# Optimization experiments

Measured on AMD Instinct MI355X. Metric: run time of the kernel, lower is better.

Reference implementation:

```python
"""One inference step (DEPTH layers) of a hybrid decoder with parallel gated token mixers.

Per layer (sandwich RMSNorm around every sub-layer, Conformer-style macaron FFNs):
  x = x + 0.5 * RMSNorm_post(SwiGLU_1(RMSNorm_pre(x)))
  h = RMSNorm(x); u = h @ W_in  (single combined projection, columns partitioned as
      [A_b | A_c | A_x | B_x | B_gate | gate_A | gate_B])
      branch A (short gated conv): yA = W_outA( A_b * dwconv3( A_c * A_x ) )
      branch B (Griffin recurrent block): yB = W_outB( gelu(B_gate) * RG-LRU( dwconv4(B_x) ) )
      m = (sigmoid(gate_A) * yA + sigmoid(gate_B) * yB) @ W_o
  x = x + RMSNorm_post(m)
  x = x + 0.5 * RMSNorm_post(SwiGLU_2(RMSNorm_pre(x)))
16 learned meta tokens are prepended to every prompt sequence and dropped from y_prompt.

Inputs:
  x_prompt      (BATCH, SEQ, D_MODEL)
  x_sample      (DEC_BATCH, DEC_SEQ, D_MODEL)
  state_conv_a  (DEPTH, DEC_BATCH, CONV_A_W-1, D_CONV)  last rows of A_c*A_x (conv-A input)
  state_conv_b  (DEPTH, DEC_BATCH, CONV_B_W-1, D_RNN)   last rows of B_x (conv-B input)
  state_rglru   (DEPTH, DEC_BATCH, D_RNN)               RG-LRU hidden state
  meta_tokens   (N_META, D_MODEL), then per-layer weights with leading DEPTH axis.
Output tuple:
  (y_prompt (BATCH, SEQ, D_MODEL),
   y_sample (DEC_BATCH, DEC_SEQ, D_MODEL),
   new_conv_a_prompt (DEPTH, BATCH, CONV_A_W-1, D_CONV),
   new_conv_b_prompt (DEPTH, BATCH, CONV_B_W-1, D_RNN),
   new_rglru_prompt  (DEPTH, BATCH, D_RNN),
   new_conv_a_sample (DEPTH, DEC_BATCH, CONV_A_W-1, D_CONV),
   new_conv_b_sample (DEPTH, DEC_BATCH, CONV_B_W-1, D_RNN),
   new_rglru_sample  (DEPTH, DEC_BATCH, D_RNN))
"""
import jax, jax.numpy as jnp
from jax import lax

D_MODEL = 1024
BATCH = 8
SEQ = 2048
DEPTH = 1
DEC_BATCH = 128
DEC_SEQ = 1

N_META = 16
D_CONV = D_MODEL
CONV_A_W = 3
D_RNN = D_MODEL
N_RNN_HEADS = 16
RNN_HEAD_DIM = D_RNN // N_RNN_HEADS
CONV_B_W = 4
RG_C = 8.0
D_FF = 2816
D_IN = 3 * D_CONV + 2 * D_RNN + 2 * D_MODEL
EPS = 1e-6


def _rmsnorm(x, g):
    xf = x.astype(jnp.float32)
    y = xf * lax.rsqrt(jnp.mean(xf * xf, axis=-1, keepdims=True) + EPS) * g.astype(jnp.float32)
    return y.astype(x.dtype)


def _swiglu(x, w_gate, w_up, w_down):
    return (jax.nn.silu(x @ w_gate) * (x @ w_up)) @ w_down


def _causal_dwconv(x, buf, w):
    T = x.shape[1]
    K = w.shape[0]
    xp = jnp.concatenate([buf.astype(x.dtype), x], axis=1)
    y = xp[:, 0:T] * w[0]
    for k in range(1, K):
        y = y + xp[:, k:k + T] * w[k]
    return y, xp[:, xp.shape[1] - (K - 1):]


def _rglru(x, h0, w_r, b_r, w_i, b_i, lam):
    Bsz, T, _ = x.shape
    xh = x.reshape(Bsz, T, N_RNN_HEADS, RNN_HEAD_DIM)
    r = jax.nn.sigmoid((jnp.einsum('bthi,hij->bthj', xh, w_r).reshape(Bsz, T, D_RNN) + b_r).astype(jnp.float32))
    i = jax.nn.sigmoid((jnp.einsum('bthi,hij->bthj', xh, w_i).reshape(Bsz, T, D_RNN) + b_i).astype(jnp.float32))
    log_a = -RG_C * r * jax.nn.softplus(-lam.astype(jnp.float32))
    a = jnp.exp(log_a)
    u = jnp.sqrt(-jnp.expm1(2.0 * log_a)) * (i * x.astype(jnp.float32))

    def step(h, au):
        a_t, u_t = au
        h = a_t * h + u_t
        return h, h

    h_last, hs = lax.scan(step, h0, (jnp.swapaxes(a, 0, 1), jnp.swapaxes(u, 0, 1)))
    return jnp.swapaxes(hs, 0, 1).astype(x.dtype), h_last


def _mixer(h, buf_a, buf_b, h0, p):
    u = h @ p['w_in']
    idx = [D_CONV, 2 * D_CONV, 3 * D_CONV, 3 * D_CONV + D_RNN,
           3 * D_CONV + 2 * D_RNN, 3 * D_CONV + 2 * D_RNN + D_MODEL]
    a_b, a_c, a_x, b_x, b_gate, g_a, g_b = jnp.split(u, idx, axis=-1)
    conv_a, new_buf_a = _causal_dwconv(a_c * a_x, buf_a, p['conv_a_w'])
    y_a = (a_b * conv_a) @ p['w_out_a']
    conv_b, new_buf_b = _causal_dwconv(b_x, buf_b, p['conv_b_w'])
    conv_b = conv_b + p['conv_b_b']
    rg, h_last = _rglru(conv_b, h0, p['w_rg_r'], p['b_rg_r'], p['w_rg_i'], p['b_rg_i'], p['rg_lambda'])
    y_b = (jax.nn.gelu(b_gate, approximate=True) * rg) @ p['w_out_b']
    merged = jax.nn.sigmoid(g_a) * y_a + jax.nn.sigmoid(g_b) * y_b
    return merged @ p['w_o'], new_buf_a, new_buf_b, h_last


def _layer(x, buf_a, buf_b, h0, p):
    x = x + 0.5 * _rmsnorm(_swiglu(_rmsnorm(x, p['g_ffn1_pre']), p['w_ffn1_gate'], p['w_ffn1_up'], p['w_ffn1_down']), p['g_ffn1_post'])
    m, nba, nbb, hl = _mixer(_rmsnorm(x, p['g_mix_pre']), buf_a, buf_b, h0, p)
    x = x + _rmsnorm(m, p['g_mix_post'])
    x = x + 0.5 * _rmsnorm(_swiglu(_rmsnorm(x, p['g_ffn2_pre']), p['w_ffn2_gate'], p['w_ffn2_up'], p['w_ffn2_down']), p['g_ffn2_post'])
    return x, nba, nbb, hl


def setup_inputs(seed: int = 0) -> dict:
    key = jax.random.key(seed)
    ks = iter(jax.random.split(key, 40))
    f32 = jnp.float32

    def nrm(shape, scale):
        return jax.random.normal(next(ks), shape, f32) * scale

    def gain(shape):
        return 1.0 + 0.05 * jax.random.normal(next(ks), shape, f32)

    L = DEPTH
    ac = jax.random.uniform(next(ks), (L, D_RNN), f32, 0.9, 0.999)
    a0 = ac ** (1.0 / RG_C)
    lam = jnp.log(a0) - jnp.log1p(-a0)
    return {
        'x_prompt': nrm((BATCH, SEQ, D_MODEL), 1.0),
        'x_sample': nrm((DEC_BATCH, DEC_SEQ, D_MODEL), 1.0),
        'state_conv_a': nrm((L, DEC_BATCH, CONV_A_W - 1, D_CONV), 1.0),
        'state_conv_b': nrm((L, DEC_BATCH, CONV_B_W - 1, D_RNN), 1.0),
        'state_rglru': nrm((L, DEC_BATCH, D_RNN), 0.5),
        'meta_tokens': nrm((N_META, D_MODEL), 1.0),
        'g_ffn1_pre': gain((L, D_MODEL)),
        'g_ffn1_post': gain((L, D_MODEL)),
        'w_ffn1_gate': nrm((L, D_MODEL, D_FF), D_MODEL ** -0.5),
        'w_ffn1_up': nrm((L, D_MODEL, D_FF), D_MODEL ** -0.5),
        'w_ffn1_down': nrm((L, D_FF, D_MODEL), D_FF ** -0.5),
        'g_mix_pre': gain((L, D_MODEL)),
        'g_mix_post': gain((L, D_MODEL)),
        'w_in': nrm((L, D_MODEL, D_IN), D_MODEL ** -0.5),
        'conv_a_w': nrm((L, CONV_A_W, D_CONV), CONV_A_W ** -0.5),
        'w_out_a': nrm((L, D_CONV, D_MODEL), D_CONV ** -0.5),
        'conv_b_w': nrm((L, CONV_B_W, D_RNN), CONV_B_W ** -0.5),
        'conv_b_b': nrm((L, D_RNN), 0.02),
        'w_rg_r': nrm((L, N_RNN_HEADS, RNN_HEAD_DIM, RNN_HEAD_DIM), RNN_HEAD_DIM ** -0.5),
        'b_rg_r': nrm((L, D_RNN), 0.02),
        'w_rg_i': nrm((L, N_RNN_HEADS, RNN_HEAD_DIM, RNN_HEAD_DIM), RNN_HEAD_DIM ** -0.5),
        'b_rg_i': nrm((L, D_RNN), 0.02),
        'rg_lambda': lam,
        'w_out_b': nrm((L, D_RNN, D_MODEL), D_RNN ** -0.5),
        'w_o': nrm((L, D_MODEL, D_MODEL), D_MODEL ** -0.5),
        'g_ffn2_pre': gain((L, D_MODEL)),
        'g_ffn2_post': gain((L, D_MODEL)),
        'w_ffn2_gate': nrm((L, D_MODEL, D_FF), D_MODEL ** -0.5),
        'w_ffn2_up': nrm((L, D_MODEL, D_FF), D_MODEL ** -0.5),
        'w_ffn2_down': nrm((L, D_FF, D_MODEL), D_FF ** -0.5),
    }


def reference(x_prompt, x_sample, state_conv_a, state_conv_b, state_rglru, meta_tokens,
              g_ffn1_pre, g_ffn1_post, w_ffn1_gate, w_ffn1_up, w_ffn1_down,
              g_mix_pre, g_mix_post, w_in, conv_a_w, w_out_a, conv_b_w, conv_b_b,
              w_rg_r, b_rg_r, w_rg_i, b_rg_i, rg_lambda, w_out_b, w_o,
              g_ffn2_pre, g_ffn2_post, w_ffn2_gate, w_ffn2_up, w_ffn2_down):
    Bp = x_prompt.shape[0]
    meta = jnp.broadcast_to(meta_tokens.astype(x_prompt.dtype)[None], (Bp, N_META, D_MODEL))
    xp = jnp.concatenate([meta, x_prompt], axis=1)
    xs = x_sample
    pa, pb, ph, sa, sb, sh = [], [], [], [], [], []
    for l in range(DEPTH):
        p = {
            'g_ffn1_pre': g_ffn1_pre[l], 'g_ffn1_post': g_ffn1_post[l],
            'w_ffn1_gate': w_ffn1_gate[l], 'w_ffn1_up': w_ffn1_up[l], 'w_ffn1_down': w_ffn1_down[l],
            'g_mix_pre': g_mix_pre[l], 'g_mix_post': g_mix_post[l], 'w_in': w_in[l],
            'conv_a_w': conv_a_w[l], 'w_out_a': w_out_a[l], 'conv_b_w': conv_b_w[l], 'conv_b_b': conv_b_b[l],
            'w_rg_r': w_rg_r[l], 'b_rg_r': b_rg_r[l], 'w_rg_i': w_rg_i[l], 'b_rg_i': b_rg_i[l],
            'rg_lambda': rg_lambda[l], 'w_out_b': w_out_b[l], 'w_o': w_o[l],
            'g_ffn2_pre': g_ffn2_pre[l], 'g_ffn2_post': g_ffn2_post[l],
            'w_ffn2_gate': w_ffn2_gate[l], 'w_ffn2_up': w_ffn2_up[l], 'w_ffn2_down': w_ffn2_down[l],
        }
        za = jnp.zeros((Bp, CONV_A_W - 1, D_CONV), xp.dtype)
        zb = jnp.zeros((Bp, CONV_B_W - 1, D_RNN), xp.dtype)
        zh = jnp.zeros((Bp, D_RNN), jnp.float32)
        xp, nba, nbb, nh = _layer(xp, za, zb, zh, p)
        pa.append(nba.astype(state_conv_a.dtype))
        pb.append(nbb.astype(state_conv_b.dtype))
        ph.append(nh.astype(state_rglru.dtype))
        xs, nba, nbb, nh = _layer(xs, state_conv_a[l], state_conv_b[l], state_rglru[l].astype(jnp.float32), p)
        sa.append(nba.astype(state_conv_a.dtype))
        sb.append(nbb.astype(state_conv_b.dtype))
        sh.append(nh.astype(state_rglru.dtype))
    y_prompt = xp[:, N_META:]
    y_sample = xs
    return (y_prompt, y_sample, jnp.stack(pa), jnp.stack(pb), jnp.stack(ph), jnp.stack(sa), jnp.stack(sb), jnp.stack(sh))
```

## Files before the change

### kernel.hip

```cpp
#include <hip/hip_runtime.h>
#include <hip/hip_cooperative_groups.h>
#include <cstdio>
namespace cg = cooperative_groups;

#ifndef REP_MASK
#define REP_MASK 0
#endif
#ifndef SINGLE_LAUNCH
#define SINGLE_LAUNCH 1
#endif

#define LAS __attribute__((address_space(3)))
typedef unsigned short bf16_t;
typedef short bf16x8 __attribute__((ext_vector_type(8)));
typedef float f32x4 __attribute__((ext_vector_type(4)));
typedef unsigned u32x4 __attribute__((ext_vector_type(4)));
typedef unsigned u32x2 __attribute__((ext_vector_type(2)));

constexpr int D = 1024, DFF = 2816, DIN = 7168;
constexpr int NB = 8, SEQ = 2048, NMETA = 16, TP = SEQ + NMETA;
constexpr int MP = NB * TP;
constexpr int NS = 128;
constexpr int M = MP + NS;
constexpr int CHUNK = 48, NCH = TP / CHUNK;
constexpr float EPS = 1e-6f;

constexpr size_t O_YP = 0, O_YS = 16777216, O_CAP = O_YS + 131072, O_CBP = O_CAP + 16384, O_RGP = O_CBP + 24576,
                 O_CAS = O_RGP + 8192, O_CBS = O_CAS + 262144, O_RGS = O_CBS + 393216;

constexpr size_t SLOT = (size_t)M * D;
constexpr size_t SB = SLOT * 2;
constexpr size_t WS_U = 0;
constexpr size_t WS_ACT = 0;
constexpr size_t WS_Y = 3 * SB;
constexpr size_t WS_PY = 4 * SB;
constexpr int MAINR = 64 * 256;
constexpr size_t WS_WGU = 5 * SB;
constexpr size_t WS_WD = WS_WGU + (size_t)5632 * 1024 * 2;
constexpr size_t WS_H = 6 * SB;
constexpr size_t WS_WIN = 7 * SB;
// ... 141 lines not shown
#pragma unroll
                for (int m = 0; m < 4; ++m)
#pragma unroll
                    for (int n = 0; n < 2; ++n) acc[a][b][m][n] = (f32x4){0.f, 0.f, 0.f, 0.f};
        cur = nxt; cA = nA; cB = nB; nt = cur.nk; ++ui;
    }
    PG8_WAIT_V(0);
    if (wr == 0) PG8_BAR;
    PG8_BAR;
#undef PG8_SA
#undef PG8_SB
#undef PG8_STAGE
#undef PG8_LDA
#undef PG8_LDB
#undef PG8_MMA
#undef PG8_WAIT_V
#undef PG8_WAIT_L
#undef PG8_BAR
#undef PG8_SCHED
}

struct EpiBF {
    static constexpr bool PERM = true;
    bf16_t* O; size_t zO; float* P; int nz;
    __device__ __forceinline__ void operator()(const f32x4 (&acc)[2][2][4][2], const Unit& u, int wr, int wc, int fr, int fq) const {
        const int col0 = u.pn * BM + wc * 32 + 8 * fq;
        if (u.part < 0) {
            const int row0 = u.pm * BM + wr * 64 + fr; bf16_t* base = O + (size_t)u.z * zO;
#pragma unroll
            for (int ai = 0; ai < 2; ++ai)
#pragma unroll
                for (int m = 0; m < 4; ++m) { bf16_t* rowp = base + (size_t)(row0 + ai * HALF + m * 16) * D + col0;
#pragma unroll
                    for (int bj = 0; bj < 2; ++bj) { const f32x4 v0 = acc[ai][bj][m][0], v1 = acc[ai][bj][m][1];
                        u32x4 w; w.x = cvt_pk_bf16(v0[0], v0[1]); w.y = cvt_pk_bf16(v0[2], v0[3]); w.z = cvt_pk_bf16(v1[0], v1[1]); w.w = cvt_pk_bf16(v1[2], v1[3]);
                        *(u32x4*)(rowp + bj * HALF) = w; } }
        } else {
            const int row0 = wr * 64 + fr; float* base = P + (size_t)(u.part * nz + u.z) * (BM * D);
#pragma unroll
            for (int ai = 0; ai < 2; ++ai)
#pragma unroll
                for (int m = 0; m < 4; ++m) { float* rowp = base + (size_t)(row0 + ai * HALF + m * 16) * D + col0;
#pragma unroll
                    for (int bj = 0; bj < 2; ++bj) { *(f32x4*)(rowp + bj * HALF) = acc[ai][bj][m][0]; *(f32x4*)(rowp + bj * HALF + 4) = acc[ai][bj][m][1]; } }
        }
    }
};
struct EpiGU {
    static constexpr bool PERM = true;
    bf16_t* O; bool dry;
    __device__ __forceinline__ void operator()(const f32x4 (&acc)[2][2][4][2], const Unit& u, int wr, int wc, int fr, int fq) const {
        if (dry) return;
        const int row0 = u.pm * BM + wr * 64 + fr, col0 = u.pn * HALF + wc * 32 + 8 * fq;
#pragma unroll
        for (int ai = 0; ai < 2; ++ai)
#pragma unroll
            for (int m = 0; m < 4; ++m) { bf16_t* rowp = O + (size_t)(row0 + ai * HALF + m * 16) * DFF + col0;
                float v[8];
#pragma unroll
                for (int n = 0; n < 2; ++n)
#pragma unroll
                    for (int j = 0; j < 4; ++j) { const float gt = acc[ai][0][m][n][j], up = acc[ai][1][m][n][j]; v[n * 4 + j] = gt * sigm(gt) * up; }
                u32x4 w; w.x = cvt_pk_bf16(v[0], v[1]); w.y = cvt_pk_bf16(v[2], v[3]); w.z = cvt_pk_bf16(v[4], v[5]); w.w = cvt_pk_bf16(v[6], v[7]);
                *(u32x4*)rowp = w; }
    }
};
struct EpiIN {
    static constexpr bool PERM = true;
    bf16_t* U;
    __device__ __forceinline__ void operator()(const f32x4 (&acc)[2][2][4][2], const Unit& u, int wr, int wc, int fr, int fq) const {
        const int row0 = u.pm * BM + wr * 64 + fr;
        if (u.pn >= 4 && u.pn < 12) {
            const int col0 = (u.pn - 4) * HALF + wc * 32 + 8 * fq; bf16_t* base = U + 2 * SLOT;
#pragma unroll
            for (int ai = 0; ai < 2; ++ai)
#pragma unroll
                for (int m = 0; m < 4; ++m) { bf16_t* rowp = base + (size_t)(row0 + ai * HALF + m * 16) * D + col0;
                    const f32x4 v0 = acc[ai][0][m][0] * acc[ai][1][m][0], v1 = acc[ai][0][m][1] * acc[ai][1][m][1];
                    u32x4 w; w.x = cvt_pk_bf16(v0[0], v0[1]); w.y = cvt_pk_bf16(v0[2], v0[3]); w.z = cvt_pk_bf16(v1[0], v1[1]); w.w = cvt_pk_bf16(v1[2], v1[3]);
                    *(u32x4*)rowp = w; }
        } else {
            int slot, ct; if (u.pn < 4) { slot = 0; ct = u.pn; } else { const int sg = (u.pn - 12) >> 2; slot = sg == 0 ? 3 : (sg == 1 ? 1 : sg + 2); ct = (u.pn - 12) & 3; }
            const int col0 = ct * BM + wc * 32 + 8 * fq; bf16_t* base = U + (size_t)slot * SLOT;
#pragma unroll
            for (int ai = 0; ai < 2; ++ai)
#pragma unroll
// ... 36 lines not shown
}
__device__ __forceinline__ void conv_load(const ConvE& e, int tid, f32x4& v0, f32x4& v1) {
    const int ntn = e.N >> 6; const int tk = e.t / ntn, tn = e.t - tk * ntn;
    const float* s0 = e.src + (size_t)(tk * 64 + (tid >> 4)) * e.N + tn * 64 + (tid & 15) * 4;
    v0 = *(const f32x4*)s0; v1 = *(const f32x4*)(s0 + (size_t)32 * e.N);
}
__device__ __forceinline__ void conv_emit(const ConvE& e, int tid, const f32x4& v0, const f32x4& v1, LAS float* sl) {
    const int ntn = e.N >> 6; const int tk = e.t / ntn, tn = e.t - tk * ntn; const int k0 = tk * 64, n0 = tn * 64;
    { LAS float* d = sl + (tid >> 4) * 65 + (tid & 15) * 4; d[0] = v0[0]; d[1] = v0[1]; d[2] = v0[2]; d[3] = v0[3]; d += 32 * 65; d[0] = v1[0]; d[1] = v1[1]; d[2] = v1[2]; d[3] = v1[3]; }
    __syncthreads();
    const int n = tid >> 3, ko = (tid & 7) * 8;
    float f[8];
#pragma unroll
    for (int i = 0; i < 8; ++i) f[i] = sl[(ko + i) * 65 + n];
    if (e.gk) {
        const f32x4 g0 = *(const f32x4*)(e.gk + k0 + ko), g1 = *(const f32x4*)(e.gk + k0 + ko + 4);
#pragma unroll
        for (int i = 0; i < 4; ++i) { f[i] *= g0[i]; f[4 + i] *= g1[i]; }
    }
    u32x4 w; w.x = cvt_pk_bf16(f[0], f[1]); w.y = cvt_pk_bf16(f[2], f[3]); w.z = cvt_pk_bf16(f[4], f[5]); w.w = cvt_pk_bf16(f[6], f[7]);
    *(u32x4*)(e.dst + (size_t)conv_map(e.mode, n0 + n) * e.K + k0 + ko) = w;
    __syncthreads();
}
__device__ __forceinline__ void convert_set(const Params& p, int set, LAS unsigned char* lds, int tid, int skip) {
    ConvE e, en; f32x4 v0, v1, n0 = {0.f, 0.f, 0.f, 0.f}, n1 = {0.f, 0.f, 0.f, 0.f};
    if ((int)blockIdx.x < skip) return;
    int T = blockIdx.x - skip; const int stride = gridDim.x - skip;
    bool have = conv_decode(p, set, T, e);
    if (have) conv_load(e, tid, v0, v1);
    while (have) {
        T += stride;
        const bool hn = conv_decode(p, set, T, en);
        if (hn) conv_load(en, tid, n0, n1);
        conv_emit(e, tid, v0, v1, (LAS float*)lds);
        e = en; v0 = n0; v1 = n1; have = hn;
    }
}

__device__ __forceinline__ void norm_phase(const Params& p, int mode, int tid, bool dry, int nsplit) {
    const int lane = tid & 63, gw = blockIdx.x * 8 + (tid >> 6), nw = gridDim.x * 8;
    const float* gpost = mode == 1 ? p.in[7] : (mode == 2 ? p.in[12] : p.in[26]);
    const float cc = mode == 2 ? 1.0f : 0.5f;
    const bf16_t* Yb = (const bf16_t*)(p.ws + WS_Y); const float* PY = (const float*)(p.ws + WS_PY); bf16_t* H = (bf16_t*)(p.ws + WS_H); float* SC = (float*)(p.ws + WS_SC);
    for (int r = gw; r < M; r += nw) {
        f32x4 xv[4];
        if (mode == 0) {
            const float* xin = x0row(p, r);
#pragma unroll
            for (int q = 0; q < 4; ++q) xv[q] = *(const f32x4*)(xin + lane * 4 + 256 * q);
        } else {
            const float sc = SC[r];
#pragma unroll
            for (int q = 0; q < 4; ++q) { const u32x2 w = *(const u32x2*)(H + (size_t)r * D + lane * 4 + 256 * q); xv[q] = (f32x4){bflo(w.x), bfhi(w.x), bflo(w.y), bfhi(w.y)} * sc; }
            f32x4 yv[4]; float ss = 0.f;
            if (r < MAINR) {
#pragma unroll
                for (int q = 0; q < 4; ++q) { const u32x2 w = *(const u32x2*)(Yb + (size_t)r * D + lane * 4 + 256 * q); yv[q] = (f32x4){bflo(w.x), bfhi(w.x), bflo(w.y), bfhi(w.y)}; }
            } else {
#pragma unroll
                for (int q = 0; q < 4; ++q) yv[q] = (f32x4){0.f, 0.f, 0.f, 0.f};
                for (int ks = 0; ks < nsplit; ++ks) {
#pragma unroll
                    for (int q = 0; q < 4; ++q) yv[q] += *(const f32x4*)(PY + ((size_t)ks * 256 + (r - MAINR)) * D + lane * 4 + 256 * q);
                }
            }
#pragma unroll
            for (int q = 0; q < 4; ++q) ss += yv[q][0] * yv[q][0] + yv[q][1] * yv[q][1] + yv[q][2] * yv[q][2] + yv[q][3] * yv[q][3];
            ss = wave_sum(ss, lane);
            const float rs = cc * rsqrtf(ss * (1.0f / D) + EPS);
#pragma unroll
            for (int q = 0; q < 4; ++q) xv[q] += yv[q] * rs * *(const f32x4*)(gpost + lane * 4 + 256 * q);
        }
        if (mode == 3) {
            float* xo;
            if (r >= MP) xo = p.out + O_YS + (size_t)(r - MP) * D;
            else { const int b = r / TP, t = r - b * TP; if (t < NMETA) continue; xo = p.out + O_YP + ((size_t)b * SEQ + (t - NMETA)) * D; }
#pragma unroll
            for (int q = 0; q < 4; ++q) *(f32x4*)(xo + lane * 4 + 256 * q) = xv[q];
        } else {
            float ss = 0.f;
#pragma unroll
            for (int q = 0; q < 4; ++q) ss += xv[q][0] * xv[q][0] + xv[q][1] * xv[q][1] + xv[q][2] * xv[q][2] + xv[q][3] * xv[q][3];
            ss = wave_sum(ss, lane);
            const float ms = ss * (1.0f / D) + EPS; const float rs = rsqrtf(ms);
            if (!dry) {
#pragma unroll
// ... 4 lines not shown
        }
    }
}

constexpr int WL_BYTES = 11264;
__device__ __forceinline__ void scan_item(const Params& p, int b, int j, int h, LAS unsigned char* wl, const LAS unsigned char* wlds, int lane, bool dry) {
    bf16_t* U = (bf16_t*)(p.ws + WS_U);
    const bf16_t* bx = U + 3 * SLOT; bf16_t* bg = U + 1 * SLOT; bf16_t* pp = (bf16_t*)p.out;
    float* summ = (float*)(p.ws + WS_SUMM);
    const int c = h * 64 + lane, fr = lane & 15, fq = lane >> 4;
    const size_t row0 = (size_t)b * TP + (size_t)j * CHUNK;
    const bf16_t* bx0 = bx + row0 * D; bf16_t* bg0 = bg + row0 * D; bf16_t* pp0 = pp + row0 * D;
    const LAS unsigned char* wq = wlds + fr * 144 + fq * 16;
    float brv[4], biv[4], lcv[4];
#pragma unroll
    for (int nt = 0; nt < 4; ++nt) { const int ch = h * 64 + nt * 16 + fr; brv[nt] = p.in[19][ch]; biv[nt] = p.in[21][ch]; lcv[nt] = ((const float*)(p.ws + WS_LC))[ch]; }
    const float w0 = p.in[16][c], w1 = p.in[16][D + c], w2 = p.in[16][2 * D + c], w3 = p.in[16][3 * D + c], cbias = p.in[17][c];
    float xm3 = 0.f, xm2 = 0.f, xm1 = 0.f;
    if (j > 0) { xm3 = bf2f(bx0[-3 * D + c]); xm2 = bf2f(bx0[-2 * D + c]); xm1 = bf2f(bx0[-1 * D + c]); }
    float hh = 0.f, ap = 1.f;
    LAS unsigned short* cbT = (LAS unsigned short*)wl;
    LAS float* xu = (LAS float*)(wl + 2304);
    LAS float* aS = (LAS float*)(wl + 2304 + 4352);
    bf16_t xr[16], gr[16], xn[16];
#pragma unroll
    for (int tt = 0; tt < 16; ++tt) xr[tt] = bx0[tt * D + c];
#pragma unroll
    for (int g = 0; g < 3; ++g) {
        const int r0 = g * 16;
#pragma unroll
        for (int tt = 0; tt < 16; ++tt) gr[tt] = bg0[(r0 + tt) * D + c];
        if (g < 2) {
#pragma unroll
            for (int tt = 0; tt < 16; ++tt) xn[tt] = bx0[(r0 + 16 + tt) * D + c];
        }
#pragma unroll
        for (int tt = 0; tt < 16; ++tt) { const float x = bf2f(xr[tt]); const float cb = w0 * xm3 + w1 * xm2 + w2 * xm1 + w3 * x + cbias; xm3 = xm2; xm2 = xm1; xm1 = x;
            cbT[tt * 72 + lane] = f2bf(cb); xu[tt * 68 + lane] = cb; }
        __builtin_amdgcn_wave_barrier();
        const bf16x8 a0 = *(const LAS bf16x8*)(cbT + fr * 72 + fq * 8), a1 = *(const LAS bf16x8*)(cbT + fr * 72 + 32 + fq * 8);
        f32x4 accR[4], accI[4];
#pragma unroll
        for (int nt = 0; nt < 4; ++nt) {
            const bf16x8 r0w = *(const LAS bf16x8*)(wq + nt * 2304), r1w = *(const LAS bf16x8*)(wq + nt * 2304 + 64);
            const bf16x8 i0w = *(const LAS bf16x8*)(wq + 9216 + nt * 2304), i1w = *(const LAS bf16x8*)(wq + 9216 + nt * 2304 + 64);
            accR[nt] = __builtin_amdgcn_mfma_f32_16x16x32_bf16(a0, r0w, (f32x4){0.f, 0.f, 0.f, 0.f}, 0, 0, 0);
            accR[nt] = __builtin_amdgcn_mfma_f32_16x16x32_bf16(a1, r1w, accR[nt], 0, 0, 0);
            accI[nt] = __builtin_amdgcn_mfma_f32_16x16x32_bf16(a0, i0w, (f32x4){0.f, 0.f, 0.f, 0.f}, 0, 0, 0);
            accI[nt] = __builtin_amdgcn_mfma_f32_16x16x32_bf16(a1, i1w, accI[nt], 0, 0, 0);
        }
#pragma unroll
        for (int nt = 0; nt < 4; ++nt)
#pragma unroll
            for (int i = 0; i < 4; ++i) { const int idx = (fq * 4 + i) * 68 + nt * 16 + fr; const float x = xu[idx];
                const float r = sigm(accR[nt][i] + brv[nt]), ig = sigm(accI[nt][i] + biv[nt]);
                const float la = lcv[nt] * r; const float a = __expf(la);
                const float z2 = 2.0f * la;
                const float m2s = -z2 * (1.0f + z2 * (0.5f + z2 * (0.16666667f + z2 * (0.041666668f + z2 * (0.0083333338f + z2 * 0.0013888889f)))));
                const float m2 = z2 > -0.25f ? m2s : 1.0f - a * a;
                xu[idx] = __builtin_amdgcn_sqrtf(m2) * ig * x; aS[idx] = a; }
        __builtin_amdgcn_wave_barrier();
#pragma unroll
        for (int tt = 0; tt < 16; ++tt) { const float a = aS[tt * 68 + lane], uu = xu[tt * 68 + lane]; hh = a * hh + uu; ap *= a;
            const float gl = gelu_tanh(bf2f(gr[tt]));
            if (!dry) bg0[(r0 + tt) * D + c] = f2bf(gl * hh);
            pp0[(r0 + tt) * D + c] = f2bf(gl * ap); }
        __builtin_amdgcn_wave_barrier();
        if (g < 2) {
#pragma unroll
            for (int tt = 0; tt < 16; ++tt) xr[tt] = xn[tt];
        }
    }
    *(float2*)(summ + (((size_t)b * NCH + j) * D + c) * 2) = make_float2(ap, hh);
    if (j == NCH - 1) { p.out[O_CBP + ((size_t)b * 3 + 0) * D + c] = xm3; p.out[O_CBP + ((size_t)b * 3 + 1) * D + c] = xm2; p.out[O_CBP + ((size_t)b * 3 + 2) * D + c] = xm1; }
}
__device__ __forceinline__ void sample_item(const Params& p, int k, int h, LAS unsigned char* wl, const LAS unsigned char* wlds, int lane) {
    bf16_t* U = (bf16_t*)(p.ws + WS_U);
    const int c = h * 64 + lane, fr = lane & 15, fq = lane >> 4;
    const size_t row0 = (size_t)MP + (size_t)k * 16; const int s0 = k * 16;
    const bf16_t* bx0 = U + 3 * SLOT + row0 * D; bf16_t* bg0 = U + 1 * SLOT + row0 * D;
    const LAS unsigned char* wq = wlds + fr * 144 + fq * 16;
    float brv[4], biv[4], lcv[4];
#pragma unroll
    for (int nt = 0; nt < 4; ++nt) { const int ch = h * 64 + nt * 16 + fr; brv[nt] = p.in[19][ch]; biv[nt] = p.in[21][ch]; lcv[nt] = ((const float*)(p.ws + WS_LC))[ch]; }
    const float w3 = p.in[16][3 * D + c];
    LAS unsigned short* cbT = (LAS unsigned short*)wl;
    LAS float* xu = (LAS float*)(wl + 2304);
    LAS float* aS = (LAS float*)(wl + 2304 + 4352);
    const float* pcb = (const float*)(p.ws + WS_PCB) + (size_t)s0 * D + c;
    {
        bf16_t xr[16]; float pc[16];
#pragma unroll
        for (int tt = 0; tt < 16; ++tt) { xr[tt] = bx0[tt * D + c]; pc[tt] = pcb[tt * D]; }
#pragma unroll
        for (int tt = 0; tt < 16; ++tt) { const float x = bf2f(xr[tt]); const float cb = pc[tt] + w3 * x;
            p.out[O_CBS + ((size_t)(s0 + tt) * 3 + 2) * D + c] = x;
            cbT[tt * 72 + lane] = f2bf(cb); xu[tt * 68 + lane] = cb; }
    }
    __builtin_amdgcn_wave_barrier();
    const bf16x8 a0 = *(const LAS bf16x8*)(cbT + fr * 72 + fq * 8), a1 = *(const LAS bf16x8*)(cbT + fr * 72 + 32 + fq * 8);
    f32x4 accR[4], accI[4];
#pragma unroll
    for (int nt = 0; nt < 4; ++nt) {
        const bf16x8 r0w = *(const LAS bf16x8*)(wq + nt * 2304), r1w = *(const LAS bf16x8*)(wq + nt * 2304 + 64);
        const bf16x8 i0w = *(const LAS bf16x8*)(wq + 9216 + nt * 2304), i1w = *(const LAS bf16x8*)(wq + 9216 + nt * 2304 + 64);
        accR[nt] = __builtin_amdgcn_mfma_f32_16x16x32_bf16(a0, r0w, (f32x4){0.f, 0.f, 0.f, 0.f}, 0, 0, 0);
        accR[nt] = __builtin_amdgcn_mfma_f32_16x16x32_bf16(a1, r1w, accR[nt], 0, 0, 0);
        accI[nt] = __builtin_amdgcn_mfma_f32_16x16x32_bf16(a0, i0w, (f32x4){0.f, 0.f, 0.f, 0.f}, 0, 0, 0);
        accI[nt] = __builtin_amdgcn_mfma_f32_16x16x32_bf16(a1, i1w, accI[nt], 0, 0, 0);
    }
#pragma unroll
    for (int nt = 0; nt < 4; ++nt)
#pragma unroll
        for (int i = 0; i < 4; ++i) { const int idx = (fq * 4 + i) * 68 + nt * 16 + fr; const float x = xu[idx];
            const float r = sigm(accR[nt][i] + brv[nt]), ig = sigm(accI[nt][i] + biv[nt]);
            const float la = lcv[nt] * r; const float a = __expf(la);
            const float z2 = 2.0f * la;
            const float m2s = -z2 * (1.0f + z2 * (0.5f + z2 * (0.16666667f + z2 * (0.041666668f + z2 * (0.0083333338f + z2 * 0.0013888889f)))));
            const float m2 = z2 > -0.25f ? m2s : 1.0f - a * a;
            xu[idx] = __builtin_amdgcn_sqrtf(m2) * ig * x; aS[idx] = a; }
    __builtin_amdgcn_wave_barrier();
    {
        float h0[16]; bf16_t gq[16];
#pragma unroll
        for (int tt = 0; tt < 16; ++tt) { h0[tt] = p.in[4][(size_t)(s0 + tt) * D + c]; gq[tt] = bg0[tt * D + c]; }
#pragma unroll
        for (int tt = 0; tt < 16; ++tt) {
            const float hn = aS[tt * 68 + lane] * h0[tt] + xu[tt * 68 + lane];
            p.out[O_RGS + (size_t)(s0 + tt) * D + c] = hn;
            bg0[tt * D + c] = f2bf(gelu_tanh(bf2f(gq[tt])) * hn);
        }
    }
    __builtin_amdgcn_wave_barrier();
}
__device__ __forceinline__ void scan_phase(const Params& p, LAS unsigned char* lds, int tid, bool dry) {
    const int wid = __builtin_amdgcn_readfirstlane(tid >> 6), lane = tid & 63;
    LAS unsigned char* wl = lds + wid * WL_BYTES;
    LAS unsigned char* wlds = lds + 8 * WL_BYTES;
    const int h = blockIdx.x & 15;
    {
        const bf16_t* wt = (const bf16_t*)(p.ws + WS_WRG);
#pragma unroll
        for (int q = 0; q < 2; ++q) { const int e = tid + q * 512, g = e >> 9, jrow = (e >> 3) & 63, pc = e & 7;
// ... 92 lines not shown
            float hp[8], cv[8], zv[8];
            { const f32x4 a0 = *(const f32x4*)pca, a1 = *(const f32x4*)(pca + 4);
#pragma unroll
              for (int e = 0; e < 4; ++e) { hp[e] = a0[e]; hp[4 + e] = a1[e]; } }
#pragma unroll
            for (int e = 0; e < 4; ++e) { cv[2 * e] = bflo(qc[e]); cv[2 * e + 1] = bfhi(qc[e]); }
#pragma unroll
            for (int e = 0; e < 8; ++e) { const float av = (e & 1) ? bfhi(qa[e >> 1]) : bflo(qa[e >> 1]); zv[e] = av * (hp[e] + cw[2 * D + c0 + e] * cv[e]); }
            u32x4 o; o.x = cvt_pk_bf16(zv[0], zv[1]); o.y = cvt_pk_bf16(zv[2], zv[3]); o.z = cvt_pk_bf16(zv[4], zv[5]); o.w = cvt_pk_bf16(zv[6], zv[7]);
            *(u32x4*)(ab + ro) = o;
            float* o1 = p.out + O_CAS + ((size_t)sm * 2 + 1) * D + c0;
            *(f32x4*)o1 = (f32x4){cv[0], cv[1], cv[2], cv[3]}; *(f32x4*)(o1 + 4) = (f32x4){cv[4], cv[5], cv[6], cv[7]};
        }
    }
}

__device__ __forceinline__ u32x4 merge_math(const u32x4& ga, const u32x4& gb, const float (&ya)[8], const float (&yb)[8]) {
    u32x4 o4;
#pragma unroll
    for (int e = 0; e < 4; ++e) { const float lo = sigm(bflo(ga[e])) * ya[2 * e] + sigm(bflo(gb[e])) * yb[2 * e], hi = sigm(bfhi(ga[e])) * ya[2 * e + 1] + sigm(bfhi(gb[e])) * yb[2 * e + 1]; o4[e] = cvt_pk_bf16(lo, hi); }
    return o4;
}
__device__ __forceinline__ void merge_phase(const Params& p, int tid) {
    const bf16_t* U = (const bf16_t*)(p.ws + WS_U); bf16_t* H = (bf16_t*)p.out; const float* PO = (const float*)(p.ws + WS_POAB);
    const size_t G = (size_t)gridDim.x * 512, NMAIN = (size_t)MAINR * 128;
    for (size_t i0 = (size_t)blockIdx.x * 512 + tid; i0 < NMAIN; i0 += 4 * G) {
        u32x4 ga[4], gb[4], a[4], b[4];
#pragma unroll
        for (int k = 0; k < 4; ++k) { const size_t i = i0 + k * G; if (i < NMAIN) { ga[k] = *(const u32x4*)(U + 4 * SLOT + i * 8); gb[k] = *(const u32x4*)(U + 5 * SLOT + i * 8); a[k] = *(const u32x4*)(U + 2 * SLOT + i * 8); b[k] = *(const u32x4*)(U + 3 * SLOT + i * 8); } }
#pragma unroll
        for (int k = 0; k < 4; ++k) { const size_t i = i0 + k * G; if (i < NMAIN) {
            float ya[8], yb[8];
#pragma unroll
            for (int e = 0; e < 4; ++e) { ya[2 * e] = bflo(a[k][e]); ya[2 * e + 1] = bfhi(a[k][e]); yb[2 * e] = bflo(b[k][e]); yb[2 * e + 1] = bfhi(b[k][e]); }
            *(u32x4*)(H + i * 8) = merge_math(ga[k], gb[k], ya, yb); } }
    }
    for (size_t i = NMAIN + (size_t)blockIdx.x * 512 + tid; i < SLOT / 8; i += G) {
        const u32x4 ga = *(const u32x4*)(U + 4 * SLOT + i * 8), gb = *(const u32x4*)(U + 5 * SLOT + i * 8);
        float ya[8], yb[8];
        const int row = (int)(i >> 7);
        const size_t o = (size_t)(row - MAINR) * D + (size_t)(i & 127) * 8;
#pragma unroll
        for (int e = 0; e < 8; ++e) { ya[e] = 0.f; yb[e] = 0.f; }
#pragma unroll
        for (int ks = 0; ks < 4; ++ks) {
            const f32x4 a0 = *(const f32x4*)(PO + (size_t)(ks * 2 + 0) * (256 * D) + o), a1 = *(const f32x4*)(PO + (size_t)(ks * 2 + 0) * (256 * D) + o + 4);
            const f32x4 b0 = *(const f32x4*)(PO + (size_t)(ks * 2 + 1) * (256 * D) + o), b1 = *(const f32x4*)(PO + (size_t)(ks * 2 + 1) * (256 * D) + o + 4);
#pragma unroll
            for (int e = 0; e < 4; ++e) { ya[e] += a0[e]; ya[4 + e] += a1[e]; yb[e] += b0[e]; yb[4 + e] += b1[e]; }
        }
        *(u32x4*)(H + i * 8) = merge_math(ga, gb, ya, yb);
    }
}

#define XB_TMO      128
#define XB_XCNT(j)  (256  + 64 * (j))
#define XB_XSUB(j)  (1280 + 64 * (j))
#define XB_XGEN(j)  (2304 + 64 * (j))
#define XB_TOP      3328
#define XB_TOPGEN   3392
#define XCD_BAR_WORDS 3456
#define XB_SPIN_CAP (1u << 18)
__device__ __forceinline__ unsigned xb_ld(unsigned* p)              { return __hip_atomic_load(p, __ATOMIC_RELAXED, __HIP_MEMORY_SCOPE_AGENT); }
__device__ __forceinline__ unsigned xb_add(unsigned* p, unsigned v) { return __hip_atomic_fetch_add(p, v, __ATOMIC_RELAXED, __HIP_MEMORY_SCOPE_AGENT); }
__device__ __forceinline__ unsigned xb_xcc_id() { return (unsigned)__builtin_amdgcn_s_getreg((3 << 11) | 20) & 0xFu; }
#define XB_SPIN(cond, bar) do { unsigned _sp = 0; while (cond) { __builtin_amdgcn_s_sleep(1); \
    if ((++_sp & 255u) == 0u) { if (xb_ld(&(bar)[XB_TMO])) break; if (_sp > XB_SPIN_CAP) { atomicAdd(&(bar)[XB_TMO], 1u); break; } } } } while (0)
struct XcdBarrier { unsigned* bar; unsigned x; volatile LAS unsigned* st; };
__device__ __forceinline__ XcdBarrier xcd_barrier_post(unsigned* bar, volatile LAS unsigned* st) {
    XcdBarrier b; b.bar = bar; b.x = xb_xcc_id(); b.st = st;
    if (threadIdx.x == 0) (void)xb_add(&bar[XB_XCNT(b.x)], 1u);
    return b;
// ... 34 lines not shown
        } else {
            XB_SPIN(xb_ld(&bar[XB_XGEN(b.x)]) == gen, bar);
            __builtin_amdgcn_fence(__ATOMIC_ACQUIRE, "agent");
            asm volatile("s_waitcnt vmcnt(0)" ::: "memory");
        }
    }
    __syncthreads();
}

constexpr int NPHASE = 14;
constexpr int LDS_BYTES = 131072 + 16;
__global__ void __launch_bounds__(512, 2) mk_fwd(Params p, int ph_lo, int ph_hi) {
    extern __shared__ __attribute__((aligned(16))) unsigned char shm[];
    LAS unsigned char* lds = (LAS unsigned char*)shm;
    cg::grid_group grid = cg::this_grid();
    if (threadIdx.x == 0) { *(LAS u32x4*)(lds + 131072) = (u32x4){0u, 0u, 0u, 0u}; }
    __syncthreads();
    const XcdBarrier xb = xcd_barrier_post((unsigned*)(p.ws + WS_BAR), (volatile LAS unsigned*)(lds + 131072));
    for (int ph2 = ph_lo * 2; ph2 < ph_hi * 2; ++ph2) {
        const int ph = ph2 >> 1; const bool dry = !(ph2 & 1);
        if (dry && !((REP_MASK >> ph) & 1)) continue;
        int tid = threadIdx.x; asm volatile("" : "+v"(tid));
        if (ph == 0) {
            convert_set(p, 0, lds, tid, 0);
            bf16_t* wt = (bf16_t*)(p.ws + WS_WRG);
            for (int o = blockIdx.x * 512 + tid; o < 2 * 65536; o += gridDim.x * 512) { const int g = o >> 16, h = (o >> 12) & 15, j = (o >> 6) & 63, i = o & 63;
                wt[o] = f2bf((g ? p.in[20] : p.in[18])[(size_t)(h * 64 + i) * 64 + j]); }
            if (blockIdx.x * 512 + tid < D) { const int ch = blockIdx.x * 512 + tid; ((float*)(p.ws + WS_LC))[ch] = -8.0f * log1pf(expf(-p.in[22][ch])); }
            for (int e = blockIdx.x * 512 + tid; e < NS * D; e += gridDim.x * 512) {
                const int sm = e >> 10, c = e & 1023;
                const float t0 = p.in[3][((size_t)sm * 3 + 0) * D + c], t1 = p.in[3][((size_t)sm * 3 + 1) * D + c], t2 = p.in[3][((size_t)sm * 3 + 2) * D + c];
                const float a0 = p.in[2][((size_t)sm * 2 + 0) * D + c], a1 = p.in[2][((size_t)sm * 2 + 1) * D + c];
                ((float*)(p.ws + WS_PCB))[e] = p.in[16][c] * t0 + p.in[16][D + c] * t1 + p.in[16][2 * D + c] * t2 + p.in[17][c];
                ((float*)(p.ws + WS_PCA))[e] = p.in[14][c] * a0 + p.in[14][D + c] * a1;
                p.out[O_CBS + ((size_t)sm * 3 + 0) * D + c] = t1; p.out[O_CBS + ((size_t)sm * 3 + 1) * D + c] = t2;
                p.out[O_CAS + ((size_t)sm * 2 + 0) * D + c] = a1;
            }
            norm_phase(p, 0, tid, dry, 0);
        } else if (ph == 1 || ph == 11) {
            pg8::Gemm g{(const bf16_t*)(p.ws + WS_H), (const bf16_t*)(p.ws + WS_WGU), M, 2 * DFF, D, 0, 0};
            pg8::StaticOrder S; S.init(M, 2 * DFF, D, gridDim.x, blockIdx.x);
            pg8::EpiGU E{(bf16_t*)(p.ws + WS_ACT), dry};
            pg8::gemm_phase(lds, g, S, E);
        } else if (ph == 2 || ph == 12 || ph == 9 || ph == 7) {
            const bool dn = (ph == 2 || ph == 12), oab = (ph == 7);
            pg8::Gemm g{dn ? (const bf16_t*)(p.ws + WS_ACT) : (oab ? (const bf16_t*)(p.ws + WS_U) : (const bf16_t*)p.out), (const bf16_t*)(p.ws + (dn ? WS_WD : (oab ? WS_WOAB : WS_WO))), M, D, dn ? DFF : D, SB, (size_t)1024 * 1024 * 2};
            pg8::SplitOrder S; S.init(oab ? 2 * D : D, dn ? DFF : D, gridDim.x, blockIdx.x, dn ? 11 : 4, 4);
            pg8::EpiBF E{(bf16_t*)(p.ws + (oab ? WS_U + 2 * SB : WS_Y)), SLOT, (float*)(p.ws + (oab ? WS_POAB : WS_PY)), oab ? 2 : 1};
            pg8::gemm_phase(lds, g, S, E);
            if (!dry && ph == 2) convert_set(p, 2, lds, tid, 44);
            if (!dry && ph == 9) convert_set(p, 1, lds, tid, 16);
        } else if (ph == 3) {
            norm_phase(p, 1, tid, dry, 11);
        } else if (ph == 4) {
            pg8::Gemm g{(const bf16_t*)(p.ws + WS_H), (const bf16_t*)(p.ws + WS_WIN), M, DIN, D, 0, 0};
            pg8::StaticOrder S; S.init(M, DIN, D, gridDim.x, blockIdx.x);
            pg8::EpiIN E{(bf16_t*)(p.ws + WS_U)};
            pg8::gemm_phase(lds, g, S, E);
        } else if (ph == 5) {
            scan_phase(p, lds, tid, dry);
        } else if (ph == 6) {
            fix_phase(p, lds, tid, dry);
            za_phase(p, tid, dry);
        } else if (ph == 8) {
            merge_phase(p, tid);
        } else if (ph == 10) {
            norm_phase(p, 2, tid, dry, 4);
        } else if (ph == 13) {
            norm_phase(p, 3, tid, dry, 11);
        }
        if (ph2 + 1 < ph_hi * 2) { if (ph_hi > NPHASE) grid.sync(); else xcd_barrier(xb); }
    }
}

// ... 26 lines not shown
```

Before: 1.244 ms.

## Store split-K partials in bf16, fast-math activations, rebalance weight conversion across phases

Split-K partial sums for the GEMM epilogues (both the PY and POAB buffers) are now written and read as bf16 instead of fp32, which halves partial-sum traffic at the cost of accuracy in the reduction. The SiLU, sigmoid, GELU and RG-LRU gate math is rewritten with exp2 and rcp intrinsics on paired values. In the scan phase the gelu loads are prefetched and hoisted out of the inner loop. Weight-conversion work is now split by tile ranges, so part of it moves from phase 0 and phase 2 into the tail of the phase-1 GEMM to balance per-phase load.

```diff
diff --git a/kernel.hip b/kernel.hip
--- a/kernel.hip
+++ b/kernel.hip
@@ -16,6 +16,7 @@
 typedef float f32x4 __attribute__((ext_vector_type(4)));
 typedef unsigned u32x4 __attribute__((ext_vector_type(4)));
 typedef unsigned u32x2 __attribute__((ext_vector_type(2)));
+typedef float f32x2 __attribute__((ext_vector_type(2)));
 
 constexpr int D = 1024, DFF = 2816, DIN = 7168;
 constexpr int NB = 8, SEQ = 2048, NMETA = 16, TP = SEQ + NMETA;
@@ -203,28 +204,19 @@
 
 struct EpiBF {
     static constexpr bool PERM = true;
-    bf16_t* O; size_t zO; float* P; int nz;
+    bf16_t* O; size_t zO; bf16_t* P; int nz;
     __device__ __forceinline__ void operator()(const f32x4 (&acc)[2][2][4][2], const Unit& u, int wr, int wc, int fr, int fq) const {
         const int col0 = u.pn * BM + wc * 32 + 8 * fq;
-        if (u.part < 0) {
-            const int row0 = u.pm * BM + wr * 64 + fr; bf16_t* base = O + (size_t)u.z * zO;
-#pragma unroll
-            for (int ai = 0; ai < 2; ++ai)
-#pragma unroll
-                for (int m = 0; m < 4; ++m) { bf16_t* rowp = base + (size_t)(row0 + ai * HALF + m * 16) * D + col0;
-#pragma unroll
-                    for (int bj = 0; bj < 2; ++bj) { const f32x4 v0 = acc[ai][bj][m][0], v1 = acc[ai][bj][m][1];
-                        u32x4 w; w.x = cvt_pk_bf16(v0[0], v0[1]); w.y = cvt_pk_bf16(v0[2], v0[3]); w.z = cvt_pk_bf16(v1[0], v1[1]); w.w = cvt_pk_bf16(v1[2], v1[3]);
-                        *(u32x4*)(rowp + bj * HALF) = w; } }
-        } else {
-            const int row0 = wr * 64 + fr; float* base = P + (size_t)(u.part * nz + u.z) * (BM * D);
-#pragma unroll
-            for (int ai = 0; ai < 2; ++ai)
-#pragma unroll
-                for (int m = 0; m < 4; ++m) { float* rowp = base + (size_t)(row0 + ai * HALF + m * 16) * D + col0;
-#pragma unroll
-                    for (int bj = 0; bj < 2; ++bj) { *(f32x4*)(rowp + bj * HALF) = acc[ai][bj][m][0]; *(f32x4*)(rowp + bj * HALF + 4) = acc[ai][bj][m][1]; } }
-        }
+        const int row0 = (u.part < 0 ? u.pm * BM : 0) + wr * 64 + fr;
+        bf16_t* base = u.part < 0 ? O + (size_t)u.z * zO : P + (size_t)(u.part * nz + u.z) * (BM * D);
+#pragma unroll
+        for (int ai = 0; ai < 2; ++ai)
+#pragma unroll
+            for (int m = 0; m < 4; ++m) { bf16_t* rowp = base + (size_t)(row0 + ai * HALF + m * 16) * D + col0;
+#pragma unroll
+                for (int bj = 0; bj < 2; ++bj) { const f32x4 v0 = acc[ai][bj][m][0], v1 = acc[ai][bj][m][1];
+                    u32x4 w; w.x = cvt_pk_bf16(v0[0], v0[1]); w.y = cvt_pk_bf16(v0[2], v0[3]); w.z = cvt_pk_bf16(v1[0], v1[1]); w.w = cvt_pk_bf16(v1[2], v1[3]);
+                    *(u32x4*)(rowp + bj * HALF) = w; } }
     }
 };
 struct EpiGU {
@@ -237,12 +229,20 @@
         for (int ai = 0; ai < 2; ++ai)
 #pragma unroll
             for (int m = 0; m < 4; ++m) { bf16_t* rowp = O + (size_t)(row0 + ai * HALF + m * 16) * DFF + col0;
-                float v[8];
+                unsigned wv[4];
 #pragma unroll
                 for (int n = 0; n < 2; ++n)
 #pragma unroll
-                    for (int j = 0; j < 4; ++j) { const float gt = acc[ai][0][m][n][j], up = acc[ai][1][m][n][j]; v[n * 4 + j] = gt * sigm(gt) * up; }
-                u32x4 w; w.x = cvt_pk_bf16(v[0], v[1]); w.y = cvt_pk_bf16(v[2], v[3]); w.z = cvt_pk_bf16(v[4], v[5]); w.w = cvt_pk_bf16(v[6], v[7]);
+                    for (int jp = 0; jp < 2; ++jp) {
+                        const f32x2 gt = {acc[ai][0][m][n][2 * jp], acc[ai][0][m][n][2 * jp + 1]}, up = {acc[ai][1][m][n][2 * jp], acc[ai][1][m][n][2 * jp + 1]};
+                        const f32x2 t = gt * (-1.44269504089f);
+                        f32x2 e; e.x = __builtin_amdgcn_exp2f(t.x); e.y = __builtin_amdgcn_exp2f(t.y);
+                        const f32x2 d = e + 1.0f;
+                        f32x2 r; r.x = __builtin_amdgcn_rcpf(d.x); r.y = __builtin_amdgcn_rcpf(d.y);
+                        const f32x2 o = (gt * up) * r;
+                        wv[n * 2 + jp] = cvt_pk_bf16(o.x, o.y);
+                    }
+                u32x4 w; w.x = wv[0]; w.y = wv[1]; w.z = wv[2]; w.w = wv[3];
                 *(u32x4*)rowp = w; }
     }
 };
@@ -325,15 +325,15 @@
     *(u32x4*)(e.dst + (size_t)conv_map(e.mode, n0 + n) * e.K + k0 + ko) = w;
     __syncthreads();
 }
-__device__ __forceinline__ void convert_set(const Params& p, int set, LAS unsigned char* lds, int tid, int skip) {
+__device__ __forceinline__ void convert_set(const Params& p, int set, LAS unsigned char* lds, int tid, int skip, int T0, int T1) {
     ConvE e, en; f32x4 v0, v1, n0 = {0.f, 0.f, 0.f, 0.f}, n1 = {0.f, 0.f, 0.f, 0.f};
     if ((int)blockIdx.x < skip) return;
-    int T = blockIdx.x - skip; const int stride = gridDim.x - skip;
-    bool have = conv_decode(p, set, T, e);
+    int T = T0 + (int)blockIdx.x - skip; const int stride = gridDim.x - skip;
+    bool have = T < T1 && conv_decode(p, set, T, e);
     if (have) conv_load(e, tid, v0, v1);
     while (have) {
         T += stride;
-        const bool hn = conv_decode(p, set, T, en);
+        const bool hn = T < T1 && conv_decode(p, set, T, en);
         if (hn) conv_load(en, tid, n0, n1);
         conv_emit(e, tid, v0, v1, (LAS float*)lds);
         e = en; v0 = n0; v1 = n1; have = hn;
@@ -344,7 +344,7 @@
     const int lane = tid & 63, gw = blockIdx.x * 8 + (tid >> 6), nw = gridDim.x * 8;
     const float* gpost = mode == 1 ? p.in[7] : (mode == 2 ? p.in[12] : p.in[26]);
     const float cc = mode == 2 ? 1.0f : 0.5f;
-    const bf16_t* Yb = (const bf16_t*)(p.ws + WS_Y); const float* PY = (const float*)(p.ws + WS_PY); bf16_t* H = (bf16_t*)(p.ws + WS_H); float* SC = (float*)(p.ws + WS_SC);
+    const bf16_t* Yb = (const bf16_t*)(p.ws + WS_Y); const bf16_t* PY = (const bf16_t*)(p.ws + WS_PY); bf16_t* H = (bf16_t*)(p.ws + WS_H); float* SC = (float*)(p.ws + WS_SC);
     for (int r = gw; r < M; r += nw) {
         f32x4 xv[4];
         if (mode == 0) {
@@ -362,9 +362,16 @@
             } else {
 #pragma unroll
                 for (int q = 0; q < 4; ++q) yv[q] = (f32x4){0.f, 0.f, 0.f, 0.f};
-                for (int ks = 0; ks < nsplit; ++ks) {
-#pragma unroll
-                    for (int q = 0; q < 4; ++q) yv[q] += *(const f32x4*)(PY + ((size_t)ks * 256 + (r - MAINR)) * D + lane * 4 + 256 * q);
+                for (int ks0 = 0; ks0 < nsplit; ks0 += 4) {
+                    f32x4 pv[4][4];
+#pragma unroll
+                    for (int k = 0; k < 4; ++k) { const int ks = (ks0 + k < nsplit) ? ks0 + k : ks0;
+#pragma unroll
+                        for (int q = 0; q < 4; ++q) { const u32x2 w = *(const u32x2*)(PY + ((size_t)ks * 256 + (r - MAINR)) * D + lane * 4 + 256 * q); pv[k][q] = (f32x4){bflo(w.x), bfhi(w.x), bflo(w.y), bfhi(w.y)}; } }
+#pragma unroll
+                    for (int k = 0; k < 4; ++k) { const float m = (ks0 + k < nsplit) ? 1.0f : 0.0f;
+#pragma unroll
+                        for (int q = 0; q < 4; ++q) yv[q] += pv[k][q] * m; }
                 }
             }
 #pragma unroll
@@ -415,17 +422,15 @@
     LAS unsigned short* cbT = (LAS unsigned short*)wl;
     LAS float* xu = (LAS float*)(wl + 2304);
     LAS float* aS = (LAS float*)(wl + 2304 + 4352);
-    bf16_t xr[16], gr[16], xn[16];
-#pragma unroll
-    for (int tt = 0; tt < 16; ++tt) xr[tt] = bx0[tt * D + c];
+    bf16_t xr[16], gr[16], xn[16], gn[16];
+#pragma unroll
+    for (int tt = 0; tt < 16; ++tt) { xr[tt] = bx0[tt * D + c]; gr[tt] = bg0[tt * D + c]; }
 #pragma unroll
     for (int g = 0; g < 3; ++g) {
         const int r0 = g * 16;
-#pragma unroll
-        for (int tt = 0; tt < 16; ++tt) gr[tt] = bg0[(r0 + tt) * D + c];
         if (g < 2) {
 #pragma unroll
-            for (int tt = 0; tt < 16; ++tt) xn[tt] = bx0[(r0 + 16 + tt) * D + c];
+            for (int tt = 0; tt < 16; ++tt) { xn[tt] = bx0[(r0 + 16 + tt) * D + c]; gn[tt] = bg0[(r0 + 16 + tt) * D + c]; }
         }
 #pragma unroll
         for (int tt = 0; tt < 16; ++tt) { const float x = bf2f(xr[tt]); const float cb = w0 * xm3 + w1 * xm2 + w2 * xm1 + w3 * x + cbias; xm3 = xm2; xm2 = xm1; xm1 = x;
@@ -445,23 +450,39 @@
 #pragma unroll
         for (int nt = 0; nt < 4; ++nt)
 #pragma unroll
-            for (int i = 0; i < 4; ++i) { const int idx = (fq * 4 + i) * 68 + nt * 16 + fr; const float x = xu[idx];
-                const float r = sigm(accR[nt][i] + brv[nt]), ig = sigm(accI[nt][i] + biv[nt]);
-                const float la = lcv[nt] * r; const float a = __expf(la);
-                const float z2 = 2.0f * la;
-                const float m2s = -z2 * (1.0f + z2 * (0.5f + z2 * (0.16666667f + z2 * (0.041666668f + z2 * (0.0083333338f + z2 * 0.0013888889f)))));
-                const float m2 = z2 > -0.25f ? m2s : 1.0f - a * a;
-                xu[idx] = __builtin_amdgcn_sqrtf(m2) * ig * x; aS[idx] = a; }
+            for (int ip = 0; ip < 2; ++ip) {
+                const int idx0 = (fq * 4 + 2 * ip) * 68 + nt * 16 + fr, idx1 = idx0 + 68;
+                const f32x2 tr = ((f32x2){accR[nt][2 * ip], accR[nt][2 * ip + 1]} + brv[nt]) * (-1.44269504089f), ti = ((f32x2){accI[nt][2 * ip], accI[nt][2 * ip + 1]} + biv[nt]) * (-1.44269504089f);
+                f32x2 er, ei; er.x = __builtin_amdgcn_exp2f(tr.x); er.y = __builtin_amdgcn_exp2f(tr.y); ei.x = __builtin_amdgcn_exp2f(ti.x); ei.y = __builtin_amdgcn_exp2f(ti.y);
+                const f32x2 dr = er + 1.0f, di = ei + 1.0f;
+                f32x2 r, ig; r.x = __builtin_amdgcn_rcpf(dr.x); r.y = __builtin_amdgcn_rcpf(dr.y); ig.x = __builtin_amdgcn_rcpf(di.x); ig.y = __builtin_amdgcn_rcpf(di.y);
+                const f32x2 la = r * lcv[nt]; const f32x2 tl = la * 1.44269504089f;
+                f32x2 a; a.x = __builtin_amdgcn_exp2f(tl.x); a.y = __builtin_amdgcn_exp2f(tl.y);
+                const f32x2 z2 = la + la;
+                const f32x2 m2s = -z2 * (z2 * (z2 * (z2 * (z2 * (z2 * 0.0013888889f + 0.0083333338f) + 0.041666668f) + 0.16666667f) + 0.5f) + 1.0f);
+                const f32x2 m2b = 1.0f - a * a;
+                f32x2 sq; sq.x = __builtin_amdgcn_sqrtf(z2.x > -0.25f ? m2s.x : m2b.x); sq.y = __builtin_amdgcn_sqrtf(z2.y > -0.25f ? m2s.y : m2b.y);
+                const f32x2 uo = sq * ig * (f32x2){xu[idx0], xu[idx1]};
+                xu[idx0] = uo.x; xu[idx1] = uo.y; aS[idx0] = a.x; aS[idx1] = a.y; }
         __builtin_amdgcn_wave_barrier();
+        f32x2 glv[8];
+#pragma unroll
+        for (int tp = 0; tp < 8; ++tp) { const f32x2 x = {bf2f(gr[2 * tp]), bf2f(gr[2 * tp + 1])};
+            const f32x2 t = x * (x * x * (-0.10294324f) + (-2.30220819f));
+            f32x2 e; e.x = __builtin_amdgcn_exp2f(t.x); e.y = __builtin_amdgcn_exp2f(t.y);
+            const f32x2 d = e + 1.0f;
+            f32x2 rr; rr.x = __builtin_amdgcn_rcpf(d.x); rr.y = __builtin_amdgcn_rcpf(d.y);
+            glv[tp] = x * rr; }
 #pragma unroll
         for (int tt = 0; tt < 16; ++tt) { const float a = aS[tt * 68 + lane], uu = xu[tt * 68 + lane]; hh = a * hh + uu; ap *= a;
-            const float gl = gelu_tanh(bf2f(gr[tt]));
-            if (!dry) bg0[(r0 + tt) * D + c] = f2bf(gl * hh);
-            pp0[(r0 + tt) * D + c] = f2bf(gl * ap); }
+            const f32x2 o = (f32x2){hh, ap} * ((tt & 1) ? glv[tt >> 1].y : glv[tt >> 1].x);
+            const unsigned w = cvt_pk_bf16(o.x, o.y);
+            if (!dry) bg0[(r0 + tt) * D + c] = (bf16_t)(w & 0xffffu);
+            pp0[(r0 + tt) * D + c] = (bf16_t)(w >> 16); }
         __builtin_amdgcn_wave_barrier();
         if (g < 2) {
 #pragma unroll
-            for (int tt = 0; tt < 16; ++tt) xr[tt] = xn[tt];
+            for (int tt = 0; tt < 16; ++tt) { xr[tt] = xn[tt]; gr[tt] = gn[tt]; }
         }
     }
     *(float2*)(summ + (((size_t)b * NCH + j) * D + c) * 2) = make_float2(ap, hh);
@@ -505,13 +526,20 @@
 #pragma unroll
     for (int nt = 0; nt < 4; ++nt)
 #pragma unroll
-        for (int i = 0; i < 4; ++i) { const int idx = (fq * 4 + i) * 68 + nt * 16 + fr; const float x = xu[idx];
-            const float r = sigm(accR[nt][i] + brv[nt]), ig = sigm(accI[nt][i] + biv[nt]);
-            const float la = lcv[nt] * r; const float a = __expf(la);
-            const float z2 = 2.0f * la;
-            const float m2s = -z2 * (1.0f + z2 * (0.5f + z2 * (0.16666667f + z2 * (0.041666668f + z2 * (0.0083333338f + z2 * 0.0013888889f)))));
-            const float m2 = z2 > -0.25f ? m2s : 1.0f - a * a;
-            xu[idx] = __builtin_amdgcn_sqrtf(m2) * ig * x; aS[idx] = a; }
+        for (int ip = 0; ip < 2; ++ip) {
+                const int idx0 = (fq * 4 + 2 * ip) * 68 + nt * 16 + fr, idx1 = idx0 + 68;
+                const f32x2 tr = ((f32x2){accR[nt][2 * ip], accR[nt][2 * ip + 1]} + brv[nt]) * (-1.44269504089f), ti = ((f32x2){accI[nt][2 * ip], accI[nt][2 * ip + 1]} + biv[nt]) * (-1.44269504089f);
+                f32x2 er, ei; er.x = __builtin_amdgcn_exp2f(tr.x); er.y = __builtin_amdgcn_exp2f(tr.y); ei.x = __builtin_amdgcn_exp2f(ti.x); ei.y = __builtin_amdgcn_exp2f(ti.y);
+                const f32x2 dr = er + 1.0f, di = ei + 1.0f;
+                f32x2 r, ig; r.x = __builtin_amdgcn_rcpf(dr.x); r.y = __builtin_amdgcn_rcpf(dr.y); ig.x = __builtin_amdgcn_rcpf(di.x); ig.y = __builtin_amdgcn_rcpf(di.y);
+                const f32x2 la = r * lcv[nt]; const f32x2 tl = la * 1.44269504089f;
+                f32x2 a; a.x = __builtin_amdgcn_exp2f(tl.x); a.y = __builtin_amdgcn_exp2f(tl.y);
+                const f32x2 z2 = la + la;
+                const f32x2 m2s = -z2 * (z2 * (z2 * (z2 * (z2 * (z2 * 0.0013888889f + 0.0083333338f) + 0.041666668f) + 0.16666667f) + 0.5f) + 1.0f);
+                const f32x2 m2b = 1.0f - a * a;
+                f32x2 sq; sq.x = __builtin_amdgcn_sqrtf(z2.x > -0.25f ? m2s.x : m2b.x); sq.y = __builtin_amdgcn_sqrtf(z2.y > -0.25f ? m2s.y : m2b.y);
+                const f32x2 uo = sq * ig * (f32x2){xu[idx0], xu[idx1]};
+                xu[idx0] = uo.x; xu[idx1] = uo.y; aS[idx0] = a.x; aS[idx1] = a.y; }
     __builtin_amdgcn_wave_barrier();
     {
         float h0[16]; bf16_t gq[16];
@@ -650,7 +678,7 @@
     return o4;
 }
 __device__ __forceinline__ void merge_phase(const Params& p, int tid) {
-    const bf16_t* U = (const bf16_t*)(p.ws + WS_U); bf16_t* H = (bf16_t*)p.out; const float* PO = (const float*)(p.ws + WS_POAB);
+    const bf16_t* U = (const bf16_t*)(p.ws + WS_U); bf16_t* H = (bf16_t*)p.out; const bf16_t* PO = (const bf16_t*)(p.ws + WS_POAB);
     const size_t G = (size_t)gridDim.x * 512, NMAIN = (size_t)MAINR * 128;
     for (size_t i0 = (size_t)blockIdx.x * 512 + tid; i0 < NMAIN; i0 += 4 * G) {
         u32x4 ga[4], gb[4], a[4], b[4];
@@ -672,10 +700,9 @@
         for (int e = 0; e < 8; ++e) { ya[e] = 0.f; yb[e] = 0.f; }
 #pragma unroll
         for (int ks = 0; ks < 4; ++ks) {
-            const f32x4 a0 = *(const f32x4*)(PO + (size_t)(ks * 2 + 0) * (256 * D) + o), a1 = *(const f32x4*)(PO + (size_t)(ks * 2 + 0) * (256 * D) + o + 4);
-            const f32x4 b0 = *(const f32x4*)(PO + (size_t)(ks * 2 + 1) * (256 * D) + o), b1 = *(const f32x4*)(PO + (size_t)(ks * 2 + 1) * (256 * D) + o + 4);
-#pragma unroll
-            for (int e = 0; e < 4; ++e) { ya[e] += a0[e]; ya[4 + e] += a1[e]; yb[e] += b0[e]; yb[4 + e] += b1[e]; }
+            const u32x4 a0 = *(const u32x4*)(PO + (size_t)(ks * 2 + 0) * (256 * D) + o), b0 = *(const u32x4*)(PO + (size_t)(ks * 2 + 1) * (256 * D) + o);
+#pragma unroll
+            for (int e = 0; e < 4; ++e) { ya[2 * e] += bflo(a0[e]); ya[2 * e + 1] += bfhi(a0[e]); yb[2 * e] += bflo(b0[e]); yb[2 * e + 1] += bfhi(b0[e]); }
         }
         *(u32x4*)(H + i * 8) = merge_math(ga, gb, ya, yb);
     }
@@ -756,7 +783,7 @@
         if (dry && !((REP_MASK >> ph) & 1)) continue;
         int tid = threadIdx.x; asm volatile("" : "+v"(tid));
         if (ph == 0) {
-            convert_set(p, 0, lds, tid, 0);
+            convert_set(p, 0, lds, tid, 0, 0, 1408);
             bf16_t* wt = (bf16_t*)(p.ws + WS_WRG);
             for (int o = blockIdx.x * 512 + tid; o < 2 * 65536; o += gridDim.x * 512) { const int g = o >> 16, h = (o >> 12) & 15, j = (o >> 6) & 63, i = o & 63;
                 wt[o] = f2bf((g ? p.in[20] : p.in[18])[(size_t)(h * 64 + i) * 64 + j]); }
@@ -776,14 +803,15 @@
             pg8::StaticOrder S; S.init(M, 2 * DFF, D, gridDim.x, blockIdx.x);
             pg8::EpiGU E{(bf16_t*)(p.ws + WS_ACT), dry};
             pg8::gemm_phase(lds, g, S, E);
+            if (!dry && ph == 1) { convert_set(p, 0, lds, tid, 150, 1408, 2112); convert_set(p, 2, lds, tid, 150, 0, 1088); }
         } else if (ph == 2 || ph == 12 || ph == 9 || ph == 7) {
             const bool dn = (ph == 2 || ph == 12), oab = (ph == 7);
             pg8::Gemm g{dn ? (const bf16_t*)(p.ws + WS_ACT) : (oab ? (const bf16_t*)(p.ws + WS_U) : (const bf16_t*)p.out), (const bf16_t*)(p.ws + (dn ? WS_WD : (oab ? WS_WOAB : WS_WO))), M, D, dn ? DFF : D, SB, (size_t)1024 * 1024 * 2};
             pg8::SplitOrder S; S.init(oab ? 2 * D : D, dn ? DFF : D, gridDim.x, blockIdx.x, dn ? 11 : 4, 4);
-            pg8::EpiBF E{(bf16_t*)(p.ws + (oab ? WS_U + 2 * SB : WS_Y)), SLOT, (float*)(p.ws + (oab ? WS_POAB : WS_PY)), oab ? 2 : 1};
+            pg8::EpiBF E{(bf16_t*)(p.ws + (oab ? WS_U + 2 * SB : WS_Y)), SLOT, (bf16_t*)(p.ws + (oab ? WS_POAB : WS_PY)), oab ? 2 : 1};
             pg8::gemm_phase(lds, g, S, E);
-            if (!dry && ph == 2) convert_set(p, 2, lds, tid, 44);
-            if (!dry && ph == 9) convert_set(p, 1, lds, tid, 16);
+            if (!dry && ph == 2) convert_set(p, 2, lds, tid, 44, 1088, 1 << 30);
+            if (!dry && ph == 9) convert_set(p, 1, lds, tid, 16, 0, 1 << 30);
         } else if (ph == 3) {
             norm_phase(p, 1, tid, dry, 11);
         } else if (ph == 4) {
```

Measured after the change: 1.207 ms. 1.03x faster.
